# Kernel tuning notes

Hardware: AMD Instinct MI355X
Metric: run time of the kernel (lower is better)

The kernel has to match this reference:

```python
import jax, jax.numpy as jnp
from jax import lax
import numpy as np

D_MODEL = 2048
BATCH = 4
SEQ = 2048
DEPTH = 2
DEC_BATCH = 32
DEC_SEQ = 4
PAST_LEN = 8192

H_A = 8
DK_A = 128
DV_A = 128
QK_A = H_A * DK_A
V_A = H_A * DV_A
CONV_K = 4
CONV_CH = 2 * QK_A + V_A
GDN_CHUNK = 64
DIL_GROUPS = ((128, 1), (512, 4), (2048, 16))
N_GROUPS = len(DIL_GROUPS)
H_G = 4
HD_B = 128
QKV_B = N_GROUPS * H_G * HD_B
OUT_B = H_G * HD_B
Q_BLOCK = 128
POOL_WINDOWS = (2, 4, 8, 16)
C_POOL = 1024
CG = C_POOL // len(POOL_WINDOWS)
POOL_HIST = max(POOL_WINDOWS) - 1
D_FF = ((8 * D_MODEL + 3 * 256 - 1) // (3 * 256)) * 256
EPS = 1e-6
L2_EPS = 1e-6
IN_SPLITS = (QK_A, QK_A, V_A, V_A, H_A, H_A, QKV_B, QKV_B, QKV_B, C_POOL, D_MODEL, D_MODEL, D_MODEL)
N_IN = sum(IN_SPLITS)


def _rms_norm(x, gain):
    xf = x.astype(jnp.float32)
    y = xf * lax.rsqrt(jnp.mean(xf * xf, axis=-1, keepdims=True) + EPS)
    return (y * gain.astype(jnp.float32)).astype(x.dtype)


def _split(x, sizes):
    cuts = [int(c) for c in np.cumsum(sizes)[:-1]]
    return jnp.split(x, cuts, axis=-1)


def _l2norm(x):
    return x * lax.rsqrt(jnp.sum(x * x, axis=-1, keepdims=True) + L2_EPS)


def _causal_conv(hist, u, w):
    T = u.shape[1]
    xp = jnp.concatenate([hist.astype(u.dtype), u], axis=1)
    out = xp[:, 0:T] * w[0]
    for j in range(1, CONV_K):
        out = out + xp[:, j:j + T] * w[j]
    return out, xp[:, -(CONV_K - 1):]


def _gdn_chunked(q, k, v, g, beta, s0, chunk):
    Bn, T, H, DK = q.shape
    DV = v.shape[-1]
    N = T // chunk

    def blocks(t):
        return t.reshape(Bn, N, chunk, H, t.shape[-1]).transpose(1, 0, 3, 2, 4)

    qc, kc, vc = blocks(q), blocks(k), blocks(v)
    gc = jnp.cumsum(g.reshape(Bn, N, chunk, H).transpose(1, 0, 3, 2), axis=-1)
    bc = beta.reshape(Bn, N, chunk, H).transpose(1, 0, 3, 2)
    incl = jnp.tril(jnp.ones((chunk, chunk), dtype=bool))
    strict = jnp.tril(jnp.ones((chunk, chunk), dtype=bool), k=-1)
    diff = gc[..., :, None] - gc[..., None, :]
    decay = jnp.where(incl, jnp.exp(jnp.where(incl, diff, 0.0)), 0.0)
    kb = kc * bc[..., None]
    lower = jnp.where(strict, jnp.einsum('nbhid,nbhjd->nbhij', kb, kc) * decay, 0.0)
    eye = jnp.eye(chunk, dtype=jnp.float32)
    tinv = lax.linalg.triangular_solve(eye + lower, jnp.broadcast_to(eye, lower.shape), left_side=True, lower=True)
    u = tinv @ (vc * bc[..., None])
    w = tinv @ (kb * jnp.exp(gc)[..., None])
    a_intra = jnp.where(incl, jnp.einsum('nbhid,nbhjd->nbhij', qc, kc) * decay, 0.0)

    def step(s, xs):
        qi, ki, ui, wi, gi, ai = xs
        v_new = ui - wi @ s
        o = (qi * jnp.exp(gi)[..., None]) @ s + ai @ v_new
        g_last = gi[..., -1]
        s = s * jnp.exp(g_last)[..., None, None] + jnp.einsum('bhcd,bhce->bhde', ki * jnp.exp(g_last[..., None] - gi)[..., None], v_new)
        return s, o

    s_final, o = lax.scan(step, s0, (qc, kc, u, w, gc, a_intra))
    o = o.transpose(1, 0, 3, 2, 4).reshape(Bn, T, H, DV)
    return o, s_final


def _dilated_group(q, k, v, q_idx, dil, n_back):
    dist = jnp.arange(n_back + 1) * dil
    idx = q_idx[:, None] - dist[None, :]
    valid = idx >= 0
    idx = jnp.maximum(idx, 0)
    kg = k[:, idx].astype(jnp.float32)
    vg = v[:, idx].astype(jnp.float32)
    s = jnp.einsum('bqhd,bqjhd->bqhj', q.astype(jnp.float32), kg) * (HD_B ** -0.5)
    s = jnp.where(valid[None, :, None, :], s, -jnp.inf)
    m = jnp.max(s, axis=-1)
    p = jnp.exp(s - m[..., None])
    return jnp.einsum('bqhj,bqjhd->bqhd', p, vg), m, jnp.sum(p, axis=-1)


def _dilated_mixture(qs, ks, vs, q_idxs):
    parts = [_dilated_group(q, k, v, qi, dil, win // dil)
             for q, k, v, qi, (win, dil) in zip(qs, ks, vs, q_idxs, DIL_GROUPS)]
    m_all = jnp.stack([pt[1] for pt in parts])
    e = jnp.exp(m_all - jnp.max(m_all, axis=0))
    num = sum(e[i][..., None] * parts[i][0] for i in range(N_GROUPS))
    den = sum(e[i] * parts[i][2] for i in range(N_GROUPS))
    return num / den[..., None]


def _dilated_prompt(q, k, v):
    Bn, S = q.shape[:2]
    nb = S // Q_BLOCK
    qb = q.reshape(Bn, nb, Q_BLOCK, N_GROUPS, H_G, HD_B).transpose(1, 0, 2, 3, 4, 5)
    k_g = [k[:, :, gi] for gi in range(N_GROUPS)]
    v_g = [v[:, :, gi] for gi in range(N_GROUPS)]

    def blk(args):
        i, qi = args
        q_idx = i * Q_BLOCK + jnp.arange(Q_BLOCK)
        return _dilated_mixture([qi[:, :, gi] for gi in range(N_GROUPS)], k_g, v_g, [q_idx] * N_GROUPS)

    o = lax.map(blk, (jnp.arange(nb), qb))
    return o.transpose(1, 0, 2, 3, 4).reshape(Bn, S, H_G, HD_B)


def _multiscale_pool(hist, u, pos):
    T = u.shape[1]
    xp = jnp.concatenate([hist.astype(u.dtype), u], axis=1)
    xf = xp.astype(jnp.float32)
    csum = jnp.concatenate([jnp.zeros_like(xf[:, :1]), jnp.cumsum(xf, axis=1)], axis=1)
    end = csum[:, POOL_HIST + 1:POOL_HIST + 1 + T]
    means = []
    for gi, win in enumerate(POOL_WINDOWS):
        ch = slice(gi * CG, (gi + 1) * CG)
        start = csum[:, POOL_HIST + 1 - win:POOL_HIST + 1 - win + T, ch]
        cnt = jnp.minimum(win, pos + 1).astype(jnp.float32)[None, :, None]
        means.append((end[..., ch] - start) / cnt)
    mixed = jnp.concatenate(means, axis=-1) - xf[:, POOL_HIST:]
    return mixed.astype(u.dtype), xp[:, -POOL_HIST:]


def _layer(x, lp, hist, prompt):
    (w_in, conv_w, a_log, dt_bias, gdn_gain, w_pool, pool_scale,
     w_br_a, w_br_b, w_br_c, w_out, w_gu, w_down,
     g_pre_mix, g_post_mix, g_pre_ffn, g_post_ffn) = lp
    conv_hist, s0, pool_hist, win_hists = hist
    Bn, T, _ = x.shape
    dt = x.dtype
    h = _rms_norm(x, g_pre_mix)
    (qa, ka, va, za, ba, aa, qb, kb, vb, uc, ga, gb, gc) = _split(h @ w_in, IN_SPLITS)

    qkv, conv_new = _causal_conv(conv_hist, jnp.concatenate([qa, ka, va], axis=-1), conv_w)
    qkv = jax.nn.silu(qkv).astype(jnp.float32)
    q, k, v = _split(qkv, (QK_A, QK_A, V_A))
    q = _l2norm(q.reshape(Bn, T, H_A, DK_A)) * (DK_A ** -0.5)
    k = _l2norm(k.reshape(Bn, T, H_A, DK_A))
    v = v.reshape(Bn, T, H_A, DV_A)
    beta = jax.nn.sigmoid(ba.astype(jnp.float32))
    g = -jnp.exp(a_log.astype(jnp.float32)) * jax.nn.softplus(aa.astype(jnp.float32) + dt_bias.astype(jnp.float32))
    chunk = GDN_CHUNK if prompt else T
    o, s_new = _gdn_chunked(q, k, v, g, beta, s0.astype(jnp.float32), chunk)
    o = o * lax.rsqrt(jnp.mean(o * o, axis=-1, keepdims=True) + EPS) * gdn_gain.astype(jnp.float32)
    o = o * jax.nn.silu(za.astype(jnp.float32).reshape(Bn, T, H_A, DV_A))
    out_a = o.reshape(Bn, T, V_A).astype(dt)

    qb = qb.reshape(Bn, T, N_GROUPS, H_G, HD_B)
    kb = kb.reshape(Bn, T, N_GROUPS, H_G, HD_B)
    vb = vb.reshape(Bn, T, N_GROUPS, H_G, HD_B)
    kv_new = [jnp.stack([kb[:, :, gi], vb[:, :, gi]], axis=2) for gi in range(N_GROUPS)]
    if prompt:
        ob = _dilated_prompt(qb, kb, vb)
        kv_all = kv_new
    else:
        kv_all = [jnp.concatenate([win_hists[gi].astype(dt), kv_new[gi]], axis=1) for gi in range(N_GROUPS)]
        q_idxs = [kv.shape[1] - T + jnp.arange(T) for kv in kv_all]
        ob = _dilated_mixture([qb[:, :, gi] for gi in range(N_GROUPS)],
                              [kv[:, :, 0] for kv in kv_all], [kv[:, :, 1] for kv in kv_all], q_idxs)
    win_new = [kv_all[gi][:, -win:] for gi, (win, _) in enumerate(DIL_GROUPS)]
    out_b = ob.reshape(Bn, T, OUT_B).astype(dt)

    pos = jnp.arange(T) + (0 if prompt else PAST_LEN)
    pooled, pool_new = _multiscale_pool(pool_hist, uc, pos)
    oc = jnp.einsum('btgc,gcd->btgd', pooled.reshape(Bn, T, len(POOL_WINDOWS), CG), w_pool).reshape(Bn, T, C_POOL) * pool_scale

    merged = (jax.nn.sigmoid(ga) * (out_a @ w_br_a)
              + jax.nn.sigmoid(gb) * (out_b @ w_br_b)
              + jax.nn.sigmoid(gc) * (oc @ w_br_c))
    x = x + _rms_norm(merged @ w_out, g_post_mix)

    gate, up = _split(_rms_norm(x, g_pre_ffn) @ w_gu, (D_FF, D_FF))
    x = x + _rms_norm((jax.nn.silu(gate) * up) @ w_down, g_post_ffn)
    return x, (win_new[0], win_new[1], win_new[2], s_new.astype(dt), conv_new, pool_new)


def setup_inputs(seed: int = 0) -> dict:
    key = jax.random.key(seed)
    ks = jax.random.split(key, 32)
    f32 = jnp.float32

    def nrm(k, shape, s=1.0):
        return jax.random.normal(k, shape, f32) * s

    wb = [min(win, PAST_LEN) for win, _ in DIL_GROUPS]
    return {
        'x_prompt': nrm(ks[0], (BATCH, SEQ, D_MODEL)),
        'x_sample': nrm(ks[1], (DEC_BATCH, DEC_SEQ, D_MODEL)),
        'cache_win1': nrm(ks[2], (DEPTH, DEC_BATCH, wb[0], 2, H_G, HD_B)),
        'cache_win2': nrm(ks[3], (DEPTH, DEC_BATCH, wb[1], 2, H_G, HD_B)),
        'cache_win3': nrm(ks[4], (DEPTH, DEC_BATCH, wb[2], 2, H_G, HD_B)),
        'state_gdn': nrm(ks[5], (DEPTH, DEC_BATCH, H_A, DK_A, DV_A), 0.1),
        'state_conv': nrm(ks[6], (DEPTH, DEC_BATCH, CONV_K - 1, CONV_CH)),
        'state_pool': nrm(ks[7], (DEPTH, DEC_BATCH, POOL_HIST, C_POOL)),
        'w_in': nrm(ks[8], (DEPTH, D_MODEL, N_IN), D_MODEL ** -0.5),
        'conv_w': nrm(ks[9], (DEPTH, CONV_K, CONV_CH), CONV_K ** -0.5),
        'a_log': jnp.log(jax.random.uniform(ks[10], (DEPTH, H_A), f32, 1.0, 16.0)),
        'dt_bias': jnp.log(jnp.expm1(jax.random.uniform(ks[11], (DEPTH, H_A), f32, 1e-3, 0.1))),
        'gdn_gain': 1.0 + nrm(ks[12], (DEPTH, DV_A), 0.02),
        'w_pool': nrm(ks[13], (DEPTH, len(POOL_WINDOWS), CG, CG), CG ** -0.5),
        'pool_scale': 1.0 + nrm(ks[14], (DEPTH, C_POOL), 0.02),
        'w_br_a': nrm(ks[15], (DEPTH, V_A, D_MODEL), V_A ** -0.5),
        'w_br_b': nrm(ks[16], (DEPTH, OUT_B, D_MODEL), OUT_B ** -0.5),
        'w_br_c': nrm(ks[17], (DEPTH, C_POOL, D_MODEL), C_POOL ** -0.5),
        'w_out': nrm(ks[18], (DEPTH, D_MODEL, D_MODEL), D_MODEL ** -0.5),
        'w_gu': nrm(ks[19], (DEPTH, D_MODEL, 2 * D_FF), D_MODEL ** -0.5),
        'w_down': nrm(ks[20], (DEPTH, D_FF, D_MODEL), D_FF ** -0.5),
        'g_pre_mix': 1.0 + nrm(ks[21], (DEPTH, D_MODEL), 0.02),
        'g_post_mix': 1.0 + nrm(ks[22], (DEPTH, D_MODEL), 0.02),
        'g_pre_ffn': 1.0 + nrm(ks[23], (DEPTH, D_MODEL), 0.02),
        'g_post_ffn': 1.0 + nrm(ks[24], (DEPTH, D_MODEL), 0.02),
    }


def reference(x_prompt, x_sample, cache_win1, cache_win2, cache_win3, state_gdn, state_conv, state_pool,
              w_in, conv_w, a_log, dt_bias, gdn_gain, w_pool, pool_scale, w_br_a, w_br_b, w_br_c,
              w_out, w_gu, w_down, g_pre_mix, g_post_mix, g_pre_ffn, g_post_ffn):
# ... rest of the reference not shown
```

## Files before the change

### kernel.hip

```cpp
#include <hip/hip_runtime.h>
#include <cstdio>
#include <cstdint>

#ifndef MK_ONE_LAUNCH
#define MK_ONE_LAUNCH 1
#endif

#define GAS __attribute__((address_space(1)))
#define CAS __attribute__((address_space(4)))
typedef const float* cfp_t;
#define LAS __attribute__((address_space(3)))
typedef unsigned short bf16;
typedef unsigned v4u __attribute__((ext_vector_type(4)));
typedef unsigned v2u __attribute__((ext_vector_type(2)));
typedef float f32x4 __attribute__((ext_vector_type(4)));
typedef float f32x2 __attribute__((ext_vector_type(2)));
typedef short bf16x8 __attribute__((ext_vector_type(8)));
typedef float f32x16 __attribute__((ext_vector_type(16)));

constexpr int D = 2048, BATCH = 4, SEQ = 2048, DEPTH = 2, DB = 32, DS = 4;
constexpr int MP = BATCH * SEQ;
constexpr int MS = DB * DS;
constexpr int MV = MP + MS;
constexpr int MT = 8448;
// ... 154 lines not shown
#undef PG8_SA
#undef PG8_SB
#undef PG8_STAGE
#undef PG8_LDA
#undef PG8_LDB
#undef PG8_MMA
#undef PG8_WAIT_V
#undef PG8_WAIT_L
#undef PG8_BAR
#undef PG8_SCHED
}
}

#define LDS_WAIT() asm volatile("s_waitcnt lgkmcnt(0)" ::: "memory")
#define VM_WAIT() asm volatile("s_waitcnt vmcnt(0)" ::: "memory")
__device__ __forceinline__ unsigned f2bf(float f) { unsigned u = __builtin_bit_cast(unsigned, f); return (u + 0x7fffu + ((u >> 16) & 1u)) >> 16; }
typedef __bf16 bf16v2 __attribute__((ext_vector_type(2)));
__device__ __forceinline__ unsigned pk2(float lo, float hi) { const f32x2 v = {lo, hi}; return __builtin_bit_cast(unsigned, __builtin_convertvector(v, bf16v2)); }
__device__ __forceinline__ float bf_lo(unsigned u) { return __builtin_bit_cast(float, u << 16); }
__device__ __forceinline__ float bf_hi(unsigned u) { return __builtin_bit_cast(float, u & 0xffff0000u); }
__device__ __forceinline__ float bf1(bf16 b) { return __builtin_bit_cast(float, ((unsigned)b) << 16); }
__device__ __forceinline__ void unpack8(const v4u u, float (&x)[8]) { x[0] = bf_lo(u.x); x[1] = bf_hi(u.x); x[2] = bf_lo(u.y); x[3] = bf_hi(u.y); x[4] = bf_lo(u.z); x[5] = bf_hi(u.z); x[6] = bf_lo(u.w); x[7] = bf_hi(u.w); }
__device__ __forceinline__ v4u pack8(const float (&x)[8]) { v4u o; o.x = pk2(x[0], x[1]); o.y = pk2(x[2], x[3]); o.z = pk2(x[4], x[5]); o.w = pk2(x[6], x[7]); return o; }
__device__ __forceinline__ float wave_sum(float v) {
#pragma unroll
    for (int o = 1; o < 64; o <<= 1) v += __shfl_xor(v, o);
    return v;
}
__device__ __forceinline__ float wave_max(float v) {
#pragma unroll
    for (int o = 1; o < 64; o <<= 1) v = fmaxf(v, __shfl_xor(v, o));
    return v;
}
__device__ __forceinline__ float sigm(float x) { return 1.f / (1.f + __expf(-x)); }
__device__ __forceinline__ float silu(float x) { return x / (1.f + __expf(-x)); }

#define XB_TMO      128
#define XB_XCNT(j)  (256  + 64 * (j))
#define XB_XSUB(j)  (1280 + 64 * (j))
#define XB_XGEN(j)  (2304 + 64 * (j))
#define XB_TOP      3328
#define XB_TOPGEN   3392
#define XCD_BAR_WORDS 3456
#define XB_SPIN_CAP (1u << 18)
__device__ __forceinline__ unsigned xb_ld(unsigned* p)              { return __hip_atomic_load(p, __ATOMIC_RELAXED, __HIP_MEMORY_SCOPE_AGENT); }
__device__ __forceinline__ unsigned xb_add(unsigned* p, unsigned v) { return __hip_atomic_fetch_add(p, v, __ATOMIC_RELAXED, __HIP_MEMORY_SCOPE_AGENT); }
__device__ __forceinline__ unsigned xb_xcc_id() { return (unsigned)__builtin_amdgcn_s_getreg((3 << 11) | 20) & 0xFu; }
#define XB_SPIN(cond, bar) do { unsigned _sp = 0; while (cond) { __builtin_amdgcn_s_sleep(1); \
    if ((++_sp & 255u) == 0u) { if (xb_ld(&(bar)[XB_TMO])) break; if (_sp > XB_SPIN_CAP) { atomicAdd(&(bar)[XB_TMO], 1u); break; } } } } while (0)
struct XcdBarrier { unsigned* bar; unsigned x; volatile LAS unsigned* st; };
__device__ __forceinline__ XcdBarrier xcd_barrier_post(unsigned* bar, volatile LAS unsigned* st) {
    XcdBarrier b; b.bar = bar; b.x = xb_xcc_id(); b.st = st;
    if (threadIdx.x == 0) (void)xb_add(&bar[XB_XCNT(b.x)], 1u);
    return b;
}
__device__ __forceinline__ void xcd_barrier_complete(unsigned* bar, unsigned x, unsigned& nloc, unsigned& nx) {
    const unsigned G = gridDim.x * gridDim.y * gridDim.z;
    unsigned sum, cnt, mine, sp = 0u;
    for (;;) {
        sum = 0u; cnt = 0u; mine = 0u;
#pragma unroll
        for (unsigned j = 0; j < 16; ++j) { const unsigned c = xb_ld(&bar[XB_XCNT(j)]); sum += c; cnt += (c > 0u) ? 1u : 0u; mine = (j == x) ? c : mine; }
        if (sum == G) break;
        __builtin_amdgcn_s_sleep(1);
        if ((++sp & 255u) == 0u) { if (xb_ld(&bar[XB_TMO])) break; if (sp > XB_SPIN_CAP) { atomicAdd(&bar[XB_TMO], 1u); break; } }
    }
// ... 110 lines not shown
        *(v4u*)(WT + (size_t)(dst_row0 + n) * ldt + k0 + 8 * c) = o; }
    LDS_WAIT(); asm volatile("" ::: "memory");
}
constexpr int IT_IN = 32 * 496, IT_BRA = 16 * 64, IT_BRB = 8 * 64, IT_BRC = 16 * 64, IT_POOL = 4 * 4 * 8, IT_OUT = 32 * 64, IT_GU = 32 * 352, IT_DOWN = 88 * 64;
constexpr int IT_LAYER = IT_IN + IT_BRA + IT_BRB + IT_BRC + IT_POOL + IT_OUT + IT_GU + IT_DOWN;
__device__ __forceinline__ void weight_item(Frame& F0, int l, int r, LAS float* scr) {
    RELANE(F0);
    unsigned char* wl = F.ws + WS_W + (size_t)l * WL_BYTES; const int lane = F.lane;
    if (r < IT_IN) { const int kb = r / 496, nb = r % 496, n0 = nb * 32; transpose_item(F.in[8] + (size_t)l * D * NIN_SRC, NIN_SRC, n0 + (n0 >= 4096 ? 16 : 0), kb * 64, (bf16*)(wl + WO_IN), D, n0, scr, lane); return; } r -= IT_IN;
    if (r < IT_BRA) { const int kb = r / 64, nb = r % 64; transpose_item(F.in[15] + (size_t)l * 1024 * D, D, nb * 32, kb * 64, (bf16*)(wl + WO_BRA), 1024, nb * 32, scr, lane); return; } r -= IT_BRA;
    if (r < IT_BRB) { const int kb = r / 64, nb = r % 64; transpose_item(F.in[16] + (size_t)l * 512 * D, D, nb * 32, kb * 64, (bf16*)(wl + WO_BRB), 512, nb * 32, scr, lane); return; } r -= IT_BRB;
    if (r < IT_BRC) { const int kb = r / 64, nb = r % 64; transpose_item(F.in[17] + (size_t)l * 1024 * D, D, nb * 32, kb * 64, (bf16*)(wl + WO_BRC), 1024, nb * 32, scr, lane); return; } r -= IT_BRC;
    if (r < IT_POOL) { const int g = r / 32, kb = (r % 32) / 8, nb = r % 8; transpose_item(F.in[13] + (size_t)(l * 4 + g) * 65536, 256, nb * 32, kb * 64, (bf16*)(wl + WO_POOL) + (size_t)g * 65536, 256, nb * 32, scr, lane, F.in[14] + (size_t)l * CPOOL + g * 256 + nb * 32); return; } r -= IT_POOL;
    if (r < IT_OUT) { const int kb = r / 64, nb = r % 64; transpose_item(F.in[18] + (size_t)l * D * D, D, nb * 32, kb * 64, (bf16*)(wl + WO_OUT), D, nb * 32, scr, lane); return; } r -= IT_OUT;
    if (r < IT_GU) { const int kb = r / 352, nb = r % 352, n0 = nb * 32, pn = n0 >> 8, bj = (n0 >> 7) & 1, rr = n0 & 127;
        transpose_item(F.in[19] + (size_t)l * D * 2 * DFF, 2 * DFF, bj * DFF + 128 * pn + rr, kb * 64, (bf16*)(wl + WO_GU), D, n0, scr, lane); return; } r -= IT_GU;
    { const int kb = r / 64, nb = r % 64; transpose_item(F.in[20] + (size_t)l * DFF * D, D, nb * 32, kb * 64, (bf16*)(wl + WO_DOWN), DFF, nb * 32, scr, lane); }
}

__device__ __forceinline__ void stage_wba(Frame& F0, int l) {
    RELANE(F0);
    LAS float* Wl = (LAS float*)F.lds; const float* w = F.in[8] + (size_t)l * D * NIN_SRC + 4096;
    for (int k = F.tid; k < D; k += NWAVES * 64) { const float* p = w + (size_t)k * NIN_SRC;
        const f32x4 a = *(const f32x4*)p, b = *(const f32x4*)(p + 4), c = *(const f32x4*)(p + 8), d = *(const f32x4*)(p + 12);
        Wl[0 * D + k] = a.x; Wl[1 * D + k] = a.y; Wl[2 * D + k] = a.z; Wl[3 * D + k] = a.w; Wl[4 * D + k] = b.x; Wl[5 * D + k] = b.y; Wl[6 * D + k] = b.z; Wl[7 * D + k] = b.w;
        Wl[8 * D + k] = c.x; Wl[9 * D + k] = c.y; Wl[10 * D + k] = c.z; Wl[11 * D + k] = c.w; Wl[12 * D + k] = d.x; Wl[13 * D + k] = d.y; Wl[14 * D + k] = d.z; Wl[15 * D + k] = d.w; }
    __syncthreads();
}
__device__ __forceinline__ void thin_rows(Frame& F0, const float* xa, const float* xb, const bf16* Y, const float* gpost, float* xout, const float* gpre, bool do_ba, int l_ba) {
    RELANE(F0);
    const int lane = F.lane, gw = F.vcu * NWAVES + F.wave, NGW = F.G * NWAVES;
    bf16* H = (bf16*)(F.ws + WS_H); float* GB = (float*)(F.ws + WS_GB);
    const LAS float* Wl = (const LAS float*)F.lds;
    for (int r = gw; r < MV; r += NGW) {
        const float* xr = (r < MP) ? xa + (size_t)r * D : xb + (size_t)(r - MP) * D;
        f32x4 v[8];
#pragma unroll
        for (int j = 0; j < 8; ++j) v[j] = *(const f32x4*)(xr + 4 * lane + 256 * j);
        if (Y) {
            const bf16* yr = Y + (size_t)r * D; f32x4 y[8]; float ss = 0.f;
#pragma unroll
            for (int j = 0; j < 8; ++j) { const v2u u = *(const v2u*)(yr + 4 * lane + 256 * j); y[j] = (f32x4){bf_lo(u.x), bf_hi(u.x), bf_lo(u.y), bf_hi(u.y)}; ss += (y[j].x * y[j].x + y[j].y * y[j].y) + (y[j].z * y[j].z + y[j].w * y[j].w); }
            const float rstd = rsqrtf(wave_sum(ss) * (1.f / D) + EPS);
#pragma unroll
            for (int j = 0; j < 8; ++j) { const f32x4 g = *(const f32x4*)(gpost + 4 * lane + 256 * j); v[j] = v[j] + y[j] * rstd * g; }
        }
        if (xout) {
#pragma unroll
            for (int j = 0; j < 8; ++j) *(f32x4*)(xout + (size_t)r * D + 4 * lane + 256 * j) = v[j];
        }
        if (gpre) {
            float ss = 0.f;
#pragma unroll
            for (int j = 0; j < 8; ++j) ss += (v[j].x * v[j].x + v[j].y * v[j].y) + (v[j].z * v[j].z + v[j].w * v[j].w);
            const float rstd = rsqrtf(wave_sum(ss) * (1.f / D) + EPS);
#pragma unroll
            for (int j = 0; j < 8; ++j) { const f32x4 g = *(const f32x4*)(gpre + 4 * lane + 256 * j); v[j] = v[j] * rstd * g;
                v2u o; o.x = pk2(v[j].x, v[j].y); o.y = pk2(v[j].z, v[j].w); *(v2u*)(H + (size_t)r * D + 4 * lane + 256 * j) = o; }
            if (do_ba) {
                float mine = 0.f;
#pragma unroll 1
                for (int c = 0; c < 16; ++c) { float p = 0.f;
#pragma unroll
                    for (int j = 0; j < 8; ++j) { const f32x4 w = *(const LAS f32x4*)(Wl + c * D + 256 * j + 4 * lane); p += (v[j].x * w.x + v[j].y * w.y) + (v[j].z * w.z + v[j].w * w.w); }
                    p = wave_sum(p); if (lane == c) mine = p; }
                if (lane < 16) { float o;
                    if (lane < 8) o = sigm(mine);
                    else { const float al = F.in[10][l_ba * HA + lane - 8], dtb = F.in[11][l_ba * HA + lane - 8]; const float z = mine + dtb; const float sp = fmaxf(z, 0.f) + log1pf(__expf(-fabsf(z))); o = -__expf(al) * sp; }
                    GB[(size_t)r * 16 + lane] = o; }
            }
        }
    }
}

__device__ __forceinline__ void prep_rows(Frame& F0, int l) {
    RELANE(F0);
    const int lane = F.lane, gw = F.vcu * NWAVES + F.wave, NGW = F.G * NWAVES;
    const bf16* PROJ = (const bf16*)(F.ws + WS_PROJ); const float* GB = (const float*)(F.ws + WS_GB); f32x4* TOK = (f32x4*)(F.ws + WS_TOK);
    bf16* QN = (bf16*)(F.ws + WS_QN); bf16* KN = (bf16*)(F.ws + WS_KN); bf16* VV = (bf16*)(F.ws + WS_VV); bf16* POOLED = (bf16*)(F.ws + WS_POOLED);
    const float* convw = F.in[9] + (size_t)l * 4 * CONVCH;
    float* out = F.out;
    for (int r = gw; r < MV; r += NGW) {
        const bool samp = r >= MP; const int b = samp ? (r - MP) / DS : r / SEQ, t = samp ? (r - MP) % DS : r % SEQ;
        const bf16* prow = PROJ + (size_t)r * NIN;
        const float* chist = F.in[6] + (size_t)(l * DB + b) * 3 * CONVCH;
        const float* phist = F.in[7] + (size_t)(l * DB + b) * PHIST * CPOOL;
        float qf[2][8], qk[2] = {0.f, 0.f};
#pragma unroll
        for (int j = 0; j < 6; ++j) {
            const int c0 = 512 * j + 8 * lane; float acc[8];
#pragma unroll
            for (int i = 0; i < 8; ++i) acc[i] = 0.f;
#pragma unroll
            for (int tap = 0; tap < 4; ++tap) {
                const int tt = t - 3 + tap; float xv[8];
                if (tt >= 0) unpack8(*(const v4u*)(prow + (ptrdiff_t)(tap - 3) * NIN + c0), xv);
                else if (samp) { const float* hp = chist + (size_t)(tt + 3) * CONVCH + c0; const f32x4 a = *(const f32x4*)hp, bq = *(const f32x4*)(hp + 4); xv[0] = a.x; xv[1] = a.y; xv[2] = a.z; xv[3] = a.w; xv[4] = bq.x; xv[5] = bq.y; xv[6] = bq.z; xv[7] = bq.w; }
                else {
#pragma unroll
                    for (int i = 0; i < 8; ++i) xv[i] = 0.f; }
                const f32x4 w0 = *(const f32x4*)(convw + tap * CONVCH + c0), w1 = *(const f32x4*)(convw + tap * CONVCH + c0 + 4);
                acc[0] += xv[0] * w0.x; acc[1] += xv[1] * w0.y; acc[2] += xv[2] * w0.z; acc[3] += xv[3] * w0.w; acc[4] += xv[4] * w1.x; acc[5] += xv[5] * w1.y; acc[6] += xv[6] * w1.z; acc[7] += xv[7] * w1.w;
            }
            float ss = 0.f;
#pragma unroll
            for (int i = 0; i < 8; ++i) { acc[i] = silu(acc[i]); ss += acc[i] * acc[i]; }
            if (j < 4) {
                ss += __shfl_xor(ss, 1); ss += __shfl_xor(ss, 2); ss += __shfl_xor(ss, 4); ss += __shfl_xor(ss, 8);
                const float sc = rsqrtf(ss + 1e-6f) * (j < 2 ? 0.08838834764831845f : 1.f);
#pragma unroll
                for (int i = 0; i < 8; ++i) acc[i] *= sc;
            }
            if (j < 2) {
#pragma unroll
                for (int i = 0; i < 8; ++i) qf[j][i] = acc[i];
                *(v4u*)(QN + (size_t)r * 1024 + c0) = pack8(acc);
            } else if (j < 4) {
                float p = 0.f;
#pragma unroll
                for (int i = 0; i < 8; ++i) p += qf[j - 2][i] * acc[i];
                p += __shfl_xor(p, 1); p += __shfl_xor(p, 2); p += __shfl_xor(p, 4); p += __shfl_xor(p, 8);
                qk[j - 2] = p;
                *(v4u*)(KN + (size_t)r * 1024 + (c0 - 1024)) = pack8(acc);
            } else *(v4u*)(VV + (size_t)r * 1024 + (c0 - 2048)) = pack8(acc);
        }
        if ((lane & 15) == 0) {
#pragma unroll
            for (int jj = 0; jj < 2; ++jj) { const int hd = 4 * jj + (lane >> 4); const float g = GB[(size_t)r * 16 + 8 + hd], be = GB[(size_t)r * 16 + hd];
                TOK[(size_t)r * 8 + hd] = (f32x4){__expf(g), be, qk[jj], g}; }
        }
#pragma unroll
        for (int j = 0; j < 2; ++j) {
            const int c0 = 512 * j + 8 * lane, gi = c0 >> 8, win = 2 << gi; float sum[8], self[8];
#pragma unroll
            for (int i = 0; i < 8; ++i) { sum[i] = 0.f; self[i] = 0.f; }
            for (int i = 0; i < 16; ++i) {
                if (i < win) {
                    const int tt = t - i; float xv[8];
                    if (tt >= 0) unpack8(*(const v4u*)(prow - (ptrdiff_t)i * NIN + PC_UC + c0), xv);
                    else if (samp) { const float* hp = phist + (size_t)(PHIST + tt) * CPOOL + c0; const f32x4 a = *(const f32x4*)hp, bq = *(const f32x4*)(hp + 4); xv[0] = a.x; xv[1] = a.y; xv[2] = a.z; xv[3] = a.w; xv[4] = bq.x; xv[5] = bq.y; xv[6] = bq.z; xv[7] = bq.w; }
                    else {
#pragma unroll
                        for (int e = 0; e < 8; ++e) xv[e] = 0.f; }
#pragma unroll
                    for (int e = 0; e < 8; ++e) { sum[e] += xv[e]; if (i == 0) self[e] = xv[e]; }
                }
            }
            const float cnt = samp ? (float)win : (float)(win < t + 1 ? win : t + 1); const float inv = 1.f / cnt; float o[8];
#pragma unroll
            for (int e = 0; e < 8; ++e) o[e] = sum[e] * inv - self[e];
            *(v4u*)(POOLED + (size_t)r * 1024 + c0) = pack8(o);
        }
        {
            const int ci = samp ? t - 1 : t - (SEQ - 3);
            if (ci >= 0) { float* dst = out + (samp ? O_SCONV + ((size_t)(l * DB + b) * 3 + ci) * CONVCH : O_PCONV + ((size_t)(l * BATCH + b) * 3 + ci) * CONVCH);
#pragma unroll
                for (int j = 0; j < 6; ++j) { const int c0 = 512 * j + 8 * lane; float xv[8]; unpack8(*(const v4u*)(prow + c0), xv);
                    *(f32x4*)(dst + c0) = (f32x4){xv[0], xv[1], xv[2], xv[3]}; *(f32x4*)(dst + c0 + 4) = (f32x4){xv[4], xv[5], xv[6], xv[7]}; } }
            const int pi = samp ? 11 + t : t - (SEQ - PHIST);
            if (pi >= 0) { float* dst = out + (samp ? O_SPOOL + ((size_t)(l * DB + b) * PHIST + pi) * CPOOL : O_PPOOL + ((size_t)(l * BATCH + b) * PHIST + pi) * CPOOL);
#pragma unroll
                for (int j = 0; j < 2; ++j) { const int c0 = 512 * j + 8 * lane; float xv[8]; unpack8(*(const v4u*)(prow + PC_UC + c0), xv);
                    *(f32x4*)(dst + c0) = (f32x4){xv[0], xv[1], xv[2], xv[3]}; *(f32x4*)(dst + c0 + 4) = (f32x4){xv[4], xv[5], xv[6], xv[7]}; } }
            if (samp && t == 0) {
                float* dst = out + O_SPOOL + (size_t)(l * DB + b) * PHIST * CPOOL; const float* src = phist + 4 * CPOOL;
                for (int i = lane; i < 11 * CPOOL / 4; i += 64) *(f32x4*)(dst + 4 * i) = *(const f32x4*)(src + 4 * i);
            }
#pragma unroll
            for (int gi = 0; gi < 3; ++gi) {
                const int win = 128 << (2 * gi); const int w = samp ? win - DS + t : t - (SEQ - win);
                if (w >= 0) {
                    const size_t obase = samp ? (gi == 0 ? O_SW1 : gi == 1 ? O_SW2 : O_SW3) : (gi == 0 ? O_PW1 : gi == 1 ? O_PW2 : O_PW3);
                    float* dst = out + obase + ((size_t)(l * (samp ? DB : BATCH) + b) * win + w) * 1024;
#pragma unroll
                    for (int kv = 0; kv < 2; ++kv) { float xv[8]; unpack8(*(const v4u*)(prow + (kv ? PC_VB : PC_KB) + gi * 512 + 8 * lane), xv);
                        *(f32x4*)(dst + kv * 512 + 8 * lane) = (f32x4){xv[0], xv[1], xv[2], xv[3]}; *(f32x4*)(dst + kv * 512 + 8 * lane + 4) = (f32x4){xv[4], xv[5], xv[6], xv[7]}; }
                }
            }
        }
    }
}

__device__ __forceinline__ void gdn_scan_item(Frame& F0, int row0, int T, int h, int s, const float* S0, float* Sout) {
    RELANE(F0);
    const int lane = F.lane, dvl = lane & 3, kg = lane >> 2;
    const bf16* QN = (const bf16*)(F.ws + WS_QN); const bf16* KN = (const bf16*)(F.ws + WS_KN); const bf16* VV = (const bf16*)(F.ws + WS_VV);
    const f32x4* TOK = (const f32x4*)(F.ws + WS_TOK); float* ORAW = (float*)(F.ws + WS_ORAW);
    float S[8];
#pragma unroll
    for (int i = 0; i < 8; ++i) S[i] = S0 ? S0[(size_t)(8 * kg + i) * 128 + 4 * s + dvl] : 0.f;
#pragma unroll 2
    for (int t = 0; t < T; ++t) {
        const size_t r = (size_t)(row0 + t);
        float kf[8], qf[8]; unpack8(*(const v4u*)(KN + r * 1024 + h * 128 + 8 * kg), kf); unpack8(*(const v4u*)(QN + r * 1024 + h * 128 + 8 * kg), qf);
        const float v = bf1(VV[r * 1024 + h * 128 + 4 * s + dvl]);
        const f32x4 tk = TOK[r * 8 + h];
        float rk = 0.f, rq = 0.f;
#pragma unroll
        for (int i = 0; i < 8; ++i) { rk += kf[i] * S[i]; rq += qf[i] * S[i]; }
        rk += __shfl_xor(rk, 4); rq += __shfl_xor(rq, 4); rk += __shfl_xor(rk, 8); rq += __shfl_xor(rq, 8);
        rk += __shfl_xor(rk, 16); rq += __shfl_xor(rq, 16); rk += __shfl_xor(rk, 32); rq += __shfl_xor(rq, 32);
        const float a = tk.x, d = tk.y * (v - a * rk), o = a * rq + tk.z * d;
#pragma unroll
        for (int i = 0; i < 8; ++i) S[i] = a * S[i] + kf[i] * d;
        if (kg == 0) ORAW[r * 1024 + h * 128 + 4 * s + dvl] = o;
    }
#pragma unroll
    for (int i = 0; i < 8; ++i) Sout[(size_t)(8 * kg + i) * 128 + 4 * s + dvl] = S[i];
}


template <int CTRL> __device__ __forceinline__ float dpp_f(float x) { return __builtin_bit_cast(float, __builtin_amdgcn_update_dpp(0, __builtin_bit_cast(int, x), CTRL, 0xf, 0xf, true)); }
__device__ __forceinline__ float row16_sum(float x) { x += dpp_f<0xB1>(x); x += dpp_f<0x4E>(x); x += dpp_f<0x124>(x); x += dpp_f<0x128>(x); return x; }

__device__ __forceinline__ bf16x8 pack_acc(const f32x16& x, int sp) {
    v4u p; p.x = pk2(x[8 * sp + 0], x[8 * sp + 1]); p.y = pk2(x[8 * sp + 2], x[8 * sp + 3]); p.z = pk2(x[8 * sp + 4], x[8 * sp + 5]); p.w = pk2(x[8 * sp + 6], x[8 * sp + 7]);
    return __builtin_bit_cast(bf16x8, p);
}
constexpr int GA_PITCH = 272, GA_LT_PITCH = 36, GA_WAVE_LDS = 32 * GA_PITCH + 32 * GA_LT_PITCH * 4 + 384;
__device__ __forceinline__ void gdn_ga_item(Frame& F0, int ch) {
    RELANE(F0);
    const int lane = F.lane, r = lane & 31, h = lane >> 5;
    const int c = ch & 63, bh = ch >> 6, hd = bh & 7, b = bh >> 3, row0 = b * SEQ + 32 * c;
    LAS unsigned char* TL = F.lds + F.wave * GA_WAVE_LDS; LAS float* LT = (LAS float*)(TL + 32 * GA_PITCH); LAS float* GS = (LAS float*)(TL + 32 * GA_PITCH + 32 * GA_LT_PITCH * 4);
    const bf16* QN = (const bf16*)(F.ws + WS_QN); const bf16* KN = (const bf16*)(F.ws + WS_KN); const bf16* VV = (const bf16*)(F.ws + WS_VV); const f32x4* TOK = (const f32x4*)(F.ws + WS_TOK);
    { const f32x4 tk = TOK[(size_t)(row0 + r) * 8 + hd]; if (h == 0) { GS[r] = tk.w; GS[32 + r] = tk.y; } }
#pragma unroll
    for (int i = 0; i < 8; ++i) { const int p = lane + 64 * i, rw = p >> 4, c16 = p & 15; *(LAS v4u*)(TL + rw * GA_PITCH + 16 * c16) = *(const v4u*)(KN + (size_t)(row0 + rw) * 1024 + hd * 128 + 8 * c16); }
    asm volatile("s_waitcnt lgkmcnt(0)" ::: "memory");
    float gcv[32], bev[32];
#pragma unroll
    for (int i = 0; i < 8; ++i) { const f32x4 a = *(const LAS f32x4*)(GS + 4 * i), bq = *(const LAS f32x4*)(GS + 32 + 4 * i);
        gcv[4 * i] = a.x; gcv[4 * i + 1] = a.y; gcv[4 * i + 2] = a.z; gcv[4 * i + 3] = a.w; bev[4 * i] = bq.x; bev[4 * i + 1] = bq.y; bev[4 * i + 2] = bq.z; bev[4 * i + 3] = bq.w; }
#pragma unroll
    for (int i = 1; i < 32; ++i) gcv[i] += gcv[i - 1];
    if (lane == 0) {
#pragma unroll
        for (int i = 0; i < 8; ++i) *(LAS f32x4*)(GS + 64 + 4 * i) = (f32x4){gcv[4 * i], gcv[4 * i + 1], gcv[4 * i + 2], gcv[4 * i + 3]}; }
    asm volatile("s_waitcnt lgkmcnt(0)" ::: "memory");
    const float gc_own = GS[64 + r], fr = (float)r;
    const bf16* kp = KN + (size_t)(row0 + r) * 1024 + hd * 128 + 8 * h; const bf16* qp = QN + (size_t)(row0 + r) * 1024 + hd * 128 + 8 * h;
    f32x16 akk, aqk;
#pragma unroll
    for (int i = 0; i < 16; ++i) { akk[i] = 0.f; aqk[i] = 0.f; }
#pragma unroll
    for (int ks = 0; ks < 8; ++ks) { const bf16x8 kf = *(const bf16x8*)(kp + 16 * ks), qf = *(const bf16x8*)(qp + 16 * ks);
// ... 443 lines not shown
#define EN(j) ((PHMASK >> (j)) & 1)
#ifndef REPMASK
#define REPMASK 0
#endif
#ifndef SUBREP
#define SUBREP 0
#endif
#define SUBR(j) for (int sr_ = 0; sr_ < 1 + ((SUBREP >> (j)) & 1); ++sr_)
#define REPEAT(j) for (int rep_ = 0; rep_ < 1 + ((REPMASK >> (j)) & 1); ++rep_)
#define REPBAR() do { if (rep_) GRID_BAR(); F.ws = launder_p(args.ws); F.out = launder_p(args.out); F.in = launder_k(ap->in); } while (0)
#define SEAM(k) do { if (IN(k) && IN((k) + 1)) GRID_BAR(); } while (0)
    const int gw = F.vcu * NWAVES + F.wave, NGW = F.G * NWAVES;
    bf16* const H = (bf16*)(F.ws + WS_H); bf16* const PROJ = (bf16*)(F.ws + WS_PROJ);

    if (EN(0) && IN(0)) REPEAT(0) { REPBAR();
        LAS float* scr = (LAS float*)(F.lds + F.wave * 16384);
        for (int it = gw; it < 2 * IT_LAYER; it += NGW) { const int l = it >= IT_LAYER ? 1 : 0; weight_item(F, l, it - l * IT_LAYER, scr); }
        __syncthreads();
        stage_wba(F, 0);
        thin_rows(F, F.in[0], F.in[1], nullptr, nullptr, nullptr, F.in[21], true, 0);
        __syncthreads();
    }
    SEAM(0);
#pragma unroll 1
    for (int l = 0; l < DEPTH; ++l) {
        const int pb = 1 + 11 * l;
        unsigned char* wl = F.ws + WS_W + (size_t)l * WL_BYTES;
        if (EN(1) && IN(pb + 0)) REPEAT(1) { REPBAR();
            pg8::Gemm g{H, (const bf16*)(wl + WO_IN), D, D, D, 0}; pg8::StaticOrder S; S.init(MT, NIN, F.G, (int)blockIdx.x);
            EpiStore E{PROJ, NIN, PC_GATE / 256};
            pg8::gemm_phase<EpiStore, pg8::StaticOrder>(F.lds, g, S, E);
        }
        SEAM(pb + 0);
        if (EN(2) && IN(pb + 1)) REPEAT(2) { REPBAR(); prep_rows(F, l); for (int it = gw; it < VT_ITEMS; it += NGW) vt_item(F, it); }
        SEAM(pb + 1);
        if (EN(3) && IN(pb + 2)) REPEAT(3) { REPBAR(); for (int it = gw; it < GCH; it += NGW) gdn_ga_item(F, it); }
        SEAM(pb + 2);
        if (EN(4) && IN(pb + 3)) REPEAT(4) { REPBAR();
            if (F.tid == 0) MISC[16] = 0u;
            { pg8::Gemm g{(const bf16*)(F.ws + WS_POOLED), (const bf16*)(wl + WO_POOL), 1024, 256, 256, 512}; pg8::StaticOrder S; S.init(MT, 1024, F.G, (int)blockIdx.x);
              EpiStore E{(bf16*)(F.ws + WS_OC), 1024, 1 << 30};
              pg8::gemm_phase<EpiStore, pg8::StaticOrder>(F.lds, g, S, E); }
            SUBR(3) for (int it = gw; it < DB * HA * 32; it += NGW) { const int s = it & 31, bh = it >> 5, b = bh >> 3, h = bh & 7;
                gdn_scan_item(F, MP + DS * b, DS, h, s, F.in[5] + (size_t)((l * DB + b) * HA + h) * 16384, F.out + O_SGDN + (size_t)((l * DB + b) * HA + h) * 16384); }
            {
                const bool scanw = (F.wave == 0) && (F.vcu < GSC_ITEMS);
                if (scanw) { SUBR(0) gdn_chunk_scan(F, l, F.vcu); }
                else {
                    const int aw = F.vcu < GSC_ITEMS ? F.vcu * 7 + F.wave - 1 : GSC_ITEMS * 7 + (F.vcu - GSC_ITEMS) * 8 + F.wave, naw = F.G * 8 - GSC_ITEMS;
                    SUBR(1) for (int it = aw; it < ATT_UNITS; it += naw) attn_unit(F, it);
                    SUBR(2) for (int it = aw; it < MS * 6; it += naw) attn_sample_item(F, l, it);
                }
            }
            side_queue(F, l, MISC + 16);
        }
        SEAM(pb + 3);
        if (EN(5) && IN(pb + 4)) REPEAT(5) { REPBAR(); gdn_gate_rows(F, l); }
        SEAM(pb + 4);
        if (EN(6) && IN(pb + 5)) REPEAT(6) { REPBAR();
            pg8::StaticOrder S; S.init(MP, D, F.G, (int)blockIdx.x); bf16* MG = (bf16*)(F.ws + WS_MERGED);
            { pg8::Gemm g{(const bf16*)(F.ws + WS_OUTA), (const bf16*)(wl + WO_BRA), 1024, 1024, 1024, 0}; EpiMerge<false> E{MG, PROJ + PC_GATE}; pg8::gemm_phase<EpiMerge<false>, pg8::StaticOrder>(F.lds, g, S, E); }
            { pg8::Gemm g{(const bf16*)(F.ws + WS_OUTB), (const bf16*)(wl + WO_BRB), 512, 512, 512, 0}; EpiMerge<true> E{MG, PROJ + PC_GATE + 2048}; pg8::gemm_phase<EpiMerge<true>, pg8::StaticOrder>(F.lds, g, S, E); }
            { pg8::Gemm g{(const bf16*)(F.ws + WS_OC), (const bf16*)(wl + WO_BRC), 1024, 1024, 1024, 0}; EpiMerge<true> E{MG, PROJ + PC_GATE + 4096}; pg8::gemm_phase<EpiMerge<true>, pg8::StaticOrder>(F.lds, g, S, E); }
            skinny_merge(F, wl);
        }
        SEAM(pb + 5);
        if (EN(7) && IN(pb + 6)) REPEAT(7) { REPBAR();
// ... 60 lines not shown
```

Baseline: 3.903 ms.

## Restructure conv/pool prep into time-blocked items with sliding windows; prefetch rows in thin_rows

Prep work is split into per-channel-slice, time-blocked items. The causal conv keeps its 4-tap history in registers, and pooling uses a running sum, so the 4x conv reads and up to 16x pool reads per row are no longer repeated. thin_rows now software-prefetches the next row's x and y while the current row is processed. The changes cost extra registers and a different work split, with more items but fewer memory reads.

```diff
diff --git a/kernel.hip b/kernel.hip
--- a/kernel.hip
+++ b/kernel.hip
@@ -210,6 +210,8 @@
     for (int o = 1; o < 64; o <<= 1) v = fmaxf(v, __shfl_xor(v, o));
     return v;
 }
+template <int CTRL> __device__ __forceinline__ float dpp_f(float x) { return __builtin_bit_cast(float, __builtin_amdgcn_update_dpp(0, __builtin_bit_cast(int, x), CTRL, 0xf, 0xf, true)); }
+__device__ __forceinline__ float row16_sum(float x) { x += dpp_f<0xB1>(x); x += dpp_f<0x4E>(x); x += dpp_f<0x124>(x); x += dpp_f<0x128>(x); return x; }
 __device__ __forceinline__ float sigm(float x) { return 1.f / (1.f + __expf(-x)); }
 __device__ __forceinline__ float silu(float x) { return x / (1.f + __expf(-x)); }
 
@@ -386,15 +388,22 @@
     const int lane = F.lane, gw = F.vcu * NWAVES + F.wave, NGW = F.G * NWAVES;
     bf16* H = (bf16*)(F.ws + WS_H); float* GB = (float*)(F.ws + WS_GB);
     const LAS float* Wl = (const LAS float*)F.lds;
+    f32x4 vn[8]; v2u yn[8];
+#define THIN_LOAD(rr) do { const int r_ = (rr); const float* xr_ = (r_ < MP) ? xa + (size_t)r_ * D : xb + (size_t)(r_ - MP) * D; \
+        _Pragma("unroll") for (int j = 0; j < 8; ++j) vn[j] = *(const f32x4*)(xr_ + 4 * lane + 256 * j); \
+        if (Y) { _Pragma("unroll") for (int j = 0; j < 8; ++j) yn[j] = *(const v2u*)(Y + (size_t)r_ * D + 4 * lane + 256 * j); } } while (0)
+#pragma unroll
+    for (int j = 0; j < 8; ++j) yn[j] = (v2u){0u, 0u};
+    if (gw < MV) THIN_LOAD(gw);
     for (int r = gw; r < MV; r += NGW) {
-        const float* xr = (r < MP) ? xa + (size_t)r * D : xb + (size_t)(r - MP) * D;
-        f32x4 v[8];
-#pragma unroll
-        for (int j = 0; j < 8; ++j) v[j] = *(const f32x4*)(xr + 4 * lane + 256 * j);
+        f32x4 v[8]; v2u yu[8];
+#pragma unroll
+        for (int j = 0; j < 8; ++j) { v[j] = vn[j]; yu[j] = yn[j]; }
+        if (r + NGW < MV) THIN_LOAD(r + NGW);
         if (Y) {
-            const bf16* yr = Y + (size_t)r * D; f32x4 y[8]; float ss = 0.f;
-#pragma unroll
-            for (int j = 0; j < 8; ++j) { const v2u u = *(const v2u*)(yr + 4 * lane + 256 * j); y[j] = (f32x4){bf_lo(u.x), bf_hi(u.x), bf_lo(u.y), bf_hi(u.y)}; ss += (y[j].x * y[j].x + y[j].y * y[j].y) + (y[j].z * y[j].z + y[j].w * y[j].w); }
+            f32x4 y[8]; float ss = 0.f;
+#pragma unroll
+            for (int j = 0; j < 8; ++j) { const v2u u = yu[j]; y[j] = (f32x4){bf_lo(u.x), bf_hi(u.x), bf_lo(u.y), bf_hi(u.y)}; ss += (y[j].x * y[j].x + y[j].y * y[j].y) + (y[j].z * y[j].z + y[j].w * y[j].w); }
             const float rstd = rsqrtf(wave_sum(ss) * (1.f / D) + EPS);
 #pragma unroll
             for (int j = 0; j < 8; ++j) { const f32x4 g = *(const f32x4*)(gpost + 4 * lane + 256 * j); v[j] = v[j] + y[j] * rstd * g; }
@@ -427,84 +436,100 @@
     }
 }
 
-__device__ __forceinline__ void prep_rows(Frame& F0, int l) {
+#undef THIN_LOAD
+
+__device__ __forceinline__ void ld8f(const float* p, float (&x)[8]) { const f32x4 a = *(const f32x4*)p, b = *(const f32x4*)(p + 4); x[0] = a.x; x[1] = a.y; x[2] = a.z; x[3] = a.w; x[4] = b.x; x[5] = b.y; x[6] = b.z; x[7] = b.w; }
+template <bool QK> __device__ __forceinline__ void conv_item(Frame& F0, int l, int row0, int T, int hmode, int sb, int j) {
+    RELANE(F0);
+    const int lane = F.lane;
+    const bf16* PROJ = (const bf16*)(F.ws + WS_PROJ); const float* convw = F.in[9] + (size_t)l * 4 * CONVCH;
+    const int c0 = QK ? 512 * j + 8 * lane : 2048 + 512 * j + 8 * lane, c1 = 1024 + 512 * j + 8 * lane;
+    float w0[4][8], w1[4][8], x0[4][8], x1[4][8];
+#pragma unroll
+    for (int tap = 0; tap < 4; ++tap) { ld8f(convw + tap * CONVCH + c0, w0[tap]); if (QK) ld8f(convw + tap * CONVCH + c1, w1[tap]); }
+#pragma unroll
+    for (int i = 0; i < 3; ++i) {
+        if (hmode == 1) { unpack8(*(const v4u*)(PROJ + (size_t)(row0 - 3 + i) * NIN + c0), x0[i + 1]); if (QK) unpack8(*(const v4u*)(PROJ + (size_t)(row0 - 3 + i) * NIN + c1), x1[i + 1]); }
+        else if (hmode == 2) { const float* hp = F.in[6] + ((size_t)(l * DB + sb) * 3 + i) * CONVCH; ld8f(hp + c0, x0[i + 1]); if (QK) ld8f(hp + c1, x1[i + 1]); }
+        else {
+#pragma unroll
+            for (int e = 0; e < 8; ++e) { x0[i + 1][e] = 0.f; x1[i + 1][e] = 0.f; } }
+    }
+    bf16* O0 = (bf16*)(F.ws + (QK ? WS_QN : WS_VV)) + 512 * j + 8 * lane; bf16* O1 = (bf16*)(F.ws + WS_KN) + 512 * j + 8 * lane;
+    const float* GB = (const float*)(F.ws + WS_GB); f32x4* TOK = (f32x4*)(F.ws + WS_TOK); const int hd = 4 * j + (lane >> 4);
+    v4u n0 = *(const v4u*)(PROJ + (size_t)row0 * NIN + c0), n1 = n0; if (QK) n1 = *(const v4u*)(PROJ + (size_t)row0 * NIN + c1);
+    for (int tb = 0; tb < T; tb += 4) {
+#pragma unroll
+        for (int u = 0; u < 4; ++u) {
+            const int t = tb + u; const size_t r = (size_t)(row0 + t);
+            unpack8(n0, x0[u]); if (QK) unpack8(n1, x1[u]);
+            if (t + 1 < T) { n0 = *(const v4u*)(PROJ + (r + 1) * NIN + c0); if (QK) n1 = *(const v4u*)(PROJ + (r + 1) * NIN + c1); }
+            float a0[8], a1[8]; float s0 = 0.f, s1 = 0.f;
+#pragma unroll
+            for (int e = 0; e < 8; ++e) {
+                a0[e] = silu(w0[3][e] * x0[u][e] + w0[2][e] * x0[(u + 3) & 3][e] + w0[1][e] * x0[(u + 2) & 3][e] + w0[0][e] * x0[(u + 1) & 3][e]); s0 += a0[e] * a0[e];
+                if (QK) { a1[e] = silu(w1[3][e] * x1[u][e] + w1[2][e] * x1[(u + 3) & 3][e] + w1[1][e] * x1[(u + 2) & 3][e] + w1[0][e] * x1[(u + 1) & 3][e]); s1 += a1[e] * a1[e]; } }
+            if (QK) {
+                const float q_sc = rsqrtf(row16_sum(s0) + 1e-6f) * 0.08838834764831845f, k_sc = rsqrtf(row16_sum(s1) + 1e-6f); float p = 0.f;
+#pragma unroll
+                for (int e = 0; e < 8; ++e) { a0[e] *= q_sc; a1[e] *= k_sc; p += a0[e] * a1[e]; }
+                p = row16_sum(p);
+                *(v4u*)(O1 + r * 1024) = pack8(a1);
+                if ((lane & 15) == 0) { const float g = GB[r * 16 + 8 + hd], be = GB[r * 16 + hd]; TOK[r * 8 + hd] = (f32x4){__expf(g), be, p, g}; }
+            }
+            *(v4u*)(O0 + r * 1024) = pack8(a0);
+        }
+    }
+}
+__device__ __forceinline__ void pool_item(Frame& F0, int l, int row0, int T, int pos0, int hmode, int sb, int j) {
+    RELANE(F0);
+    const int lane = F.lane, win = 2 << (2 * j + (lane >> 5)), cc = 512 * j + 8 * lane;
+    const bf16* U = (const bf16*)(F.ws + WS_PROJ) + PC_UC + cc; const float* hist = F.in[7] + (size_t)(l * DB + sb) * PHIST * CPOOL + cc;
+    bf16* PO = (bf16*)(F.ws + WS_POOLED) + cc;
+    float S[8];
+#pragma unroll
+    for (int e = 0; e < 8; ++e) S[e] = 0.f;
+    for (int i = 1; i < 16; ++i) if (i < win) { float x[8]; bool ok = true;
+        if (hmode == 2) ld8f(hist + (size_t)(PHIST - i) * CPOOL, x); else if (pos0 - i >= 0) unpack8(*(const v4u*)(U + (size_t)(row0 - i) * NIN), x); else ok = false;
+        if (ok) {
+#pragma unroll
+            for (int e = 0; e < 8; ++e) S[e] += x[e]; } }
+    for (int t = 0; t < T; ++t) {
+        float xn[8], xo[8]; unpack8(*(const v4u*)(U + (size_t)(row0 + t) * NIN), xn);
+        const int to = t - win + 1;
+        bool oko = true;
+        if (hmode == 2) { if (to >= 0) unpack8(*(const v4u*)(U + (size_t)(row0 + to) * NIN), xo); else ld8f(hist + (size_t)(PHIST + to) * CPOOL, xo); }
+        else if (pos0 + to >= 0) unpack8(*(const v4u*)(U + (size_t)(row0 + to) * NIN), xo); else oko = false;
+        const float cnt = hmode == 2 ? (float)win : (float)(win < pos0 + t + 1 ? win : pos0 + t + 1), inv = 1.f / cnt; float o[8];
+#pragma unroll
+        for (int e = 0; e < 8; ++e) { S[e] += xn[e]; o[e] = S[e] * inv - xn[e]; }
+        *(v4u*)(PO + (size_t)(row0 + t) * 1024) = pack8(o);
+        if (oko) {
+#pragma unroll
+            for (int e = 0; e < 8; ++e) S[e] -= xo[e]; }
+    }
+}
+constexpr int CV_BLK = 16, CV_NB = SEQ / CV_BLK;
+constexpr int CV_P_ITEMS = BATCH * CV_NB * 2, CV_S_ITEMS = DB * 2;
+constexpr int PREP_ITEMS = 2 * (CV_P_ITEMS + CV_S_ITEMS) + CV_P_ITEMS + CV_S_ITEMS;
+__device__ __forceinline__ void prep_item(Frame& F, int l, int it) {
+    int kind = 0;
+    if (it >= CV_P_ITEMS + CV_S_ITEMS) { it -= CV_P_ITEMS + CV_S_ITEMS; kind = 1; if (it >= CV_P_ITEMS + CV_S_ITEMS) { it -= CV_P_ITEMS + CV_S_ITEMS; kind = 2; } }
+    int row0, T, hmode, sb = 0, pos0; const int j = it & 1;
+    if (it < CV_P_ITEMS) { const int blk = (it >> 1) % CV_NB, b = (it >> 1) / CV_NB; row0 = b * SEQ + blk * CV_BLK; T = CV_BLK; hmode = blk ? 1 : 0; pos0 = blk * CV_BLK; }
+    else { sb = (it - CV_P_ITEMS) >> 1; row0 = MP + DS * sb; T = DS; hmode = 2; pos0 = 0; }
+    if (kind == 0) conv_item<true>(F, l, row0, T, hmode, sb, j); else if (kind == 1) conv_item<false>(F, l, row0, T, hmode, sb, j); else pool_item(F, l, row0, T, pos0, hmode, sb, j);
+}
+
+__device__ __forceinline__ void prep_out_rows(Frame& F0, int l) {
     RELANE(F0);
     const int lane = F.lane, gw = F.vcu * NWAVES + F.wave, NGW = F.G * NWAVES;
-    const bf16* PROJ = (const bf16*)(F.ws + WS_PROJ); const float* GB = (const float*)(F.ws + WS_GB); f32x4* TOK = (f32x4*)(F.ws + WS_TOK);
-    bf16* QN = (bf16*)(F.ws + WS_QN); bf16* KN = (bf16*)(F.ws + WS_KN); bf16* VV = (bf16*)(F.ws + WS_VV); bf16* POOLED = (bf16*)(F.ws + WS_POOLED);
-    const float* convw = F.in[9] + (size_t)l * 4 * CONVCH;
+    const bf16* PROJ = (const bf16*)(F.ws + WS_PROJ);
     float* out = F.out;
     for (int r = gw; r < MV; r += NGW) {
         const bool samp = r >= MP; const int b = samp ? (r - MP) / DS : r / SEQ, t = samp ? (r - MP) % DS : r % SEQ;
         const bf16* prow = PROJ + (size_t)r * NIN;
-        const float* chist = F.in[6] + (size_t)(l * DB + b) * 3 * CONVCH;
         const float* phist = F.in[7] + (size_t)(l * DB + b) * PHIST * CPOOL;
-        float qf[2][8], qk[2] = {0.f, 0.f};
-#pragma unroll
-        for (int j = 0; j < 6; ++j) {
-            const int c0 = 512 * j + 8 * lane; float acc[8];
-#pragma unroll
-            for (int i = 0; i < 8; ++i) acc[i] = 0.f;
-#pragma unroll
-            for (int tap = 0; tap < 4; ++tap) {
-                const int tt = t - 3 + tap; float xv[8];
-                if (tt >= 0) unpack8(*(const v4u*)(prow + (ptrdiff_t)(tap - 3) * NIN + c0), xv);
-                else if (samp) { const float* hp = chist + (size_t)(tt + 3) * CONVCH + c0; const f32x4 a = *(const f32x4*)hp, bq = *(const f32x4*)(hp + 4); xv[0] = a.x; xv[1] = a.y; xv[2] = a.z; xv[3] = a.w; xv[4] = bq.x; xv[5] = bq.y; xv[6] = bq.z; xv[7] = bq.w; }
-                else {
-#pragma unroll
-                    for (int i = 0; i < 8; ++i) xv[i] = 0.f; }
-                const f32x4 w0 = *(const f32x4*)(convw + tap * CONVCH + c0), w1 = *(const f32x4*)(convw + tap * CONVCH + c0 + 4);
-                acc[0] += xv[0] * w0.x; acc[1] += xv[1] * w0.y; acc[2] += xv[2] * w0.z; acc[3] += xv[3] * w0.w; acc[4] += xv[4] * w1.x; acc[5] += xv[5] * w1.y; acc[6] += xv[6] * w1.z; acc[7] += xv[7] * w1.w;
-            }
-            float ss = 0.f;
-#pragma unroll
-            for (int i = 0; i < 8; ++i) { acc[i] = silu(acc[i]); ss += acc[i] * acc[i]; }
-            if (j < 4) {
-                ss += __shfl_xor(ss, 1); ss += __shfl_xor(ss, 2); ss += __shfl_xor(ss, 4); ss += __shfl_xor(ss, 8);
-                const float sc = rsqrtf(ss + 1e-6f) * (j < 2 ? 0.08838834764831845f : 1.f);
-#pragma unroll
-                for (int i = 0; i < 8; ++i) acc[i] *= sc;
-            }
-            if (j < 2) {
-#pragma unroll
-                for (int i = 0; i < 8; ++i) qf[j][i] = acc[i];
-                *(v4u*)(QN + (size_t)r * 1024 + c0) = pack8(acc);
-            } else if (j < 4) {
-                float p = 0.f;
-#pragma unroll
-                for (int i = 0; i < 8; ++i) p += qf[j - 2][i] * acc[i];
-                p += __shfl_xor(p, 1); p += __shfl_xor(p, 2); p += __shfl_xor(p, 4); p += __shfl_xor(p, 8);
-                qk[j - 2] = p;
-                *(v4u*)(KN + (size_t)r * 1024 + (c0 - 1024)) = pack8(acc);
-            } else *(v4u*)(VV + (size_t)r * 1024 + (c0 - 2048)) = pack8(acc);
-        }
-        if ((lane & 15) == 0) {
-#pragma unroll
-            for (int jj = 0; jj < 2; ++jj) { const int hd = 4 * jj + (lane >> 4); const float g = GB[(size_t)r * 16 + 8 + hd], be = GB[(size_t)r * 16 + hd];
-                TOK[(size_t)r * 8 + hd] = (f32x4){__expf(g), be, qk[jj], g}; }
-        }
-#pragma unroll
-        for (int j = 0; j < 2; ++j) {
-            const int c0 = 512 * j + 8 * lane, gi = c0 >> 8, win = 2 << gi; float sum[8], self[8];
-#pragma unroll
-            for (int i = 0; i < 8; ++i) { sum[i] = 0.f; self[i] = 0.f; }
-            for (int i = 0; i < 16; ++i) {
-                if (i < win) {
-                    const int tt = t - i; float xv[8];
-                    if (tt >= 0) unpack8(*(const v4u*)(prow - (ptrdiff_t)i * NIN + PC_UC + c0), xv);
-                    else if (samp) { const float* hp = phist + (size_t)(PHIST + tt) * CPOOL + c0; const f32x4 a = *(const f32x4*)hp, bq = *(const f32x4*)(hp + 4); xv[0] = a.x; xv[1] = a.y; xv[2] = a.z; xv[3] = a.w; xv[4] = bq.x; xv[5] = bq.y; xv[6] = bq.z; xv[7] = bq.w; }
-                    else {
-#pragma unroll
-                        for (int e = 0; e < 8; ++e) xv[e] = 0.f; }
-#pragma unroll
-                    for (int e = 0; e < 8; ++e) { sum[e] += xv[e]; if (i == 0) self[e] = xv[e]; }
-                }
-            }
-            const float cnt = samp ? (float)win : (float)(win < t + 1 ? win : t + 1); const float inv = 1.f / cnt; float o[8];
-#pragma unroll
-            for (int e = 0; e < 8; ++e) o[e] = sum[e] * inv - self[e];
-            *(v4u*)(POOLED + (size_t)r * 1024 + c0) = pack8(o);
-        }
         {
             const int ci = samp ? t - 1 : t - (SEQ - 3);
             if (ci >= 0) { float* dst = out + (samp ? O_SCONV + ((size_t)(l * DB + b) * 3 + ci) * CONVCH : O_PCONV + ((size_t)(l * BATCH + b) * 3 + ci) * CONVCH);
@@ -563,9 +588,6 @@
     for (int i = 0; i < 8; ++i) Sout[(size_t)(8 * kg + i) * 128 + 4 * s + dvl] = S[i];
 }
 
-
-template <int CTRL> __device__ __forceinline__ float dpp_f(float x) { return __builtin_bit_cast(float, __builtin_amdgcn_update_dpp(0, __builtin_bit_cast(int, x), CTRL, 0xf, 0xf, true)); }
-__device__ __forceinline__ float row16_sum(float x) { x += dpp_f<0xB1>(x); x += dpp_f<0x4E>(x); x += dpp_f<0x124>(x); x += dpp_f<0x128>(x); return x; }
 
 __device__ __forceinline__ bf16x8 pack_acc(const f32x16& x, int sp) {
     v4u p; p.x = pk2(x[8 * sp + 0], x[8 * sp + 1]); p.y = pk2(x[8 * sp + 2], x[8 * sp + 3]); p.z = pk2(x[8 * sp + 4], x[8 * sp + 5]); p.w = pk2(x[8 * sp + 6], x[8 * sp + 7]);
@@ -1075,7 +1097,7 @@
             pg8::gemm_phase<EpiStore, pg8::StaticOrder>(F.lds, g, S, E);
         }
         SEAM(pb + 0);
-        if (EN(2) && IN(pb + 1)) REPEAT(2) { REPBAR(); prep_rows(F, l); for (int it = gw; it < VT_ITEMS; it += NGW) vt_item(F, it); }
+        if (EN(2) && IN(pb + 1)) REPEAT(2) { REPBAR(); for (int it = gw; it < PREP_ITEMS; it += NGW) prep_item(F, l, it); prep_out_rows(F, l); for (int it = gw; it < VT_ITEMS; it += NGW) vt_item(F, it); }
         SEAM(pb + 1);
         if (EN(3) && IN(pb + 2)) REPEAT(3) { REPBAR(); for (int it = gw; it < GCH; it += NGW) gdn_ga_item(F, it); }
         SEAM(pb + 2);
```

Measured after the change: 3.792 ms. 1.03x faster.
